# Optimization experiments

Measured on AMD Instinct MI355X. Metric: run time of the kernel, lower is better.

The kernel has to match this reference:

```python
import math
import jax
import jax.numpy as jnp
from jax import lax

D_MODEL = 1024
BATCH = 8
SEQ = 4096
DEPTH = 4

GRID_W = 64
CTX_LEN = 256
N_MIXERS = 2
HEAD_DIM = 64
RWKV_HEADS = D_MODEL // HEAD_DIM
DECAY_LORA = 64
AAA_LORA = 64
MV_LORA = 32
GATE_LORA = 160
N_MIX_COEF = 6
DIFF_HEADS = D_MODEL // (2 * HEAD_DIM)
D_FF = 4 * D_MODEL
Q_BLOCK = 128
ROPE_THETA = 10000.0
ROPE_PAIRS = HEAD_DIM // 4
NORM_EPS = 1e-6
SUBLN_EPS = 1e-5
GN_EPS = 64e-5
N_RWKV = (DEPTH + 1) // 2
N_DIFF = DEPTH // 2
N_VRES = N_RWKV - 1


def _rmsnorm(x, g, eps=NORM_EPS):
    xf = x.astype(jnp.float32)
    y = xf * lax.rsqrt(jnp.mean(jnp.square(xf), axis=-1, keepdims=True) + eps)
    return (y * g).astype(x.dtype)


def _modulate(h, shift, scale):
    return h * (1 + scale) + shift


def _sqrelu_mlp(h, w1, w2):
    return jnp.square(jax.nn.relu(h @ w1)) @ w2


def _rope_tables(L):
    rows = L // GRID_W
    row = jnp.repeat(jnp.arange(rows, dtype=jnp.int32), GRID_W)
    col = jnp.tile(jnp.arange(GRID_W, dtype=jnp.int32), rows)
    inv = ROPE_THETA ** (-jnp.arange(ROPE_PAIRS, dtype=jnp.float32) / ROPE_PAIRS)
    ang_r = row.astype(jnp.float32)[:, None] * inv[None, :]
    ang_c = col.astype(jnp.float32)[:, None] * inv[None, :]
    return (jnp.cos(ang_r), jnp.sin(ang_r), jnp.cos(ang_c), jnp.sin(ang_c))


def _rope_half(x, cos, sin):
    x1, x2 = jnp.split(x, 2, axis=-1)
    return jnp.concatenate([x1 * cos - x2 * sin, x1 * sin + x2 * cos], axis=-1)


def _rope2d(x, rope):
    cos_r, sin_r, cos_c, sin_c = rope
    xr, xc = jnp.split(x, 2, axis=-1)
    return jnp.concatenate([_rope_half(xr, cos_r, sin_r), _rope_half(xc, cos_c, sin_c)], axis=-1).astype(x.dtype)


def _token_shift(h):
    z = jnp.zeros_like(h[:, :1])
    prev = jnp.concatenate([z, h[:, :-1]], axis=1)
    nxt = jnp.concatenate([h[:, 1:], z], axis=1)
    return 0.5 * (prev + nxt) - h


def _rwkv_features(h, mix, w_rkv, w0, w1, w2, a0, a1, a2, g1, g2, k_k, k_a, vres):
    B, T, _ = h.shape
    xx = _token_shift(h)
    xr, xw, xk, xv, xa, xg = (h + xx * mix[m] for m in range(N_MIX_COEF))
    r, k, v = jnp.einsum('sbtd,sde->sbte', jnp.stack([xr, xk, xv]), w_rkv)
    decays = tuple(
        jnp.exp(-jnp.exp(-jax.nn.softplus(-(w0[d] + jnp.tanh(xw @ w1[d]) @ w2[d]).astype(jnp.float32)) - 0.5))
        for d in range(2))
    gates = tuple(jax.nn.sigmoid(xg @ g1[d]) @ g2[d] for d in range(2))
    a = jax.nn.sigmoid(a0 + (xa @ a1) @ a2)
    if vres is not None:
        v_first, v0, v1, v2 = vres
        v = v + (v_first - v) * jax.nn.sigmoid(v0 + (xv @ v1) @ v2)
    kk = (k * k_k).reshape(B, T, RWKV_HEADS, HEAD_DIM)
    inv_norm = lax.rsqrt(jnp.maximum(jnp.sum(jnp.square(kk.astype(jnp.float32)), -1, keepdims=True), 1e-24))
    kk = (kk * inv_norm.astype(kk.dtype)).reshape(B, T, D_MODEL)
    k = k * (1 + (a - 1) * k_a)
    return (r, k, v, kk, a, decays, gates)


def _wkv_scan(r, decay, k, v, a_vec, b_vec, s0, reverse):
    B, T, _ = r.shape

    def to_steps(t):
        return jnp.moveaxis(t.astype(jnp.float32).reshape(B, T, RWKV_HEADS, HEAD_DIM), 1, 0)

    def step(S, inp):
        r_t, w_t, k_t, v_t, a_t, b_t = inp
        sa = jnp.einsum('bhvk,bhk->bhv', S, a_t)
        S = S * w_t[:, :, None, :] + sa[..., None] * b_t[:, :, None, :] + v_t[..., None] * k_t[:, :, None, :]
        return S, jnp.einsum('bhvk,bhk->bhv', S, r_t)

    s_fin, o = lax.scan(step, s0, tuple(to_steps(t) for t in (r, decay, k, v, a_vec, b_vec)), reverse=reverse)
    return s_fin, jnp.moveaxis(o, 0, 1).reshape(B, T, D_MODEL)


def _group_norm(o, g, b):
    B, T, _ = o.shape
    oh = o.astype(jnp.float32).reshape(B, T, RWKV_HEADS, HEAD_DIM)
    mu = jnp.mean(oh, axis=-1, keepdims=True)
    var = jnp.mean(jnp.square(oh - mu), axis=-1, keepdims=True)
    on = ((oh - mu) * lax.rsqrt(var + GN_EPS)).reshape(B, T, D_MODEL)
    return on * g + b


def _rwkv_output(f, o_f, o_b, r_k, ln_g, ln_b, w_o):
    r, k, v, _, _, _, gates = f
    B, T, _ = r.shape
    hs = (B, T, RWKV_HEADS, HEAD_DIM)
    bonus = (jnp.sum((r * k).reshape(hs) * r_k, axis=-1, keepdims=True) * v.reshape(hs)).reshape(B, T, D_MODEL)
    y_f = (_group_norm(o_f, ln_g, ln_b).astype(r.dtype) + bonus) * gates[0]
    y_b = (_group_norm(o_b, ln_g, ln_b).astype(r.dtype) + bonus) * gates[1]
    return (y_f + y_b) @ w_o


def _scan_dir(f, d, s_init, reverse):
    r, k, v, kk, a, decays, _ = f
    return _wkv_scan(r, decays[d], k, v, -kk, kk * a, s_init, reverse)


def _rwkv_mixer(h_lat, h_ctx, feat_params, out_params, vres_lat, vres_ctx, need_ctx_out):
    f_ctx = _rwkv_features(h_ctx, *feat_params, vres_ctx)
    f_lat = _rwkv_features(h_lat, *feat_params, vres_lat)
    s0 = jnp.zeros((h_lat.shape[0], RWKV_HEADS, HEAD_DIM, HEAD_DIM), jnp.float32)
    s_cf, o_cf = _scan_dir(f_ctx, 0, s0, False)
    _, o_lf = _scan_dir(f_lat, 0, s_cf, False)
    s_cb, o_cb = _scan_dir(f_ctx, 1, s0, True)
    _, o_lb = _scan_dir(f_lat, 1, s_cb, True)
    y_lat = _rwkv_output(f_lat, o_lf.astype(h_lat.dtype), o_lb.astype(h_lat.dtype), *out_params)
    y_ctx = _rwkv_output(f_ctx, o_cf.astype(h_ctx.dtype), o_cb.astype(h_ctx.dtype), *out_params) if need_ctx_out else None
    return y_lat, y_ctx, f_lat[2], f_ctx[2]


def _diff_attention(h_lat, h_ctx, w_qkv, w_o, lq1, lk1, lq2, lk2, subln_g, lambda_init, rope, need_ctx_out):
    B, L, _ = h_lat.shape

    def project(h):
        T = h.shape[1]
        q, k, v = jnp.split(h @ w_qkv, 3, axis=-1)
        q = q.reshape(B, T, DIFF_HEADS, 2, HEAD_DIM).transpose(0, 2, 3, 1, 4)
        k = k.reshape(B, T, DIFF_HEADS, 2, HEAD_DIM).transpose(0, 2, 3, 1, 4)
        v = v.reshape(B, T, DIFF_HEADS, 2 * HEAD_DIM).transpose(0, 2, 1, 3)
        return q, k, v

    q_l, k_l, v_l = project(h_lat)
    _, k_c, v_c = project(h_ctx) if not need_ctx_out else (None, None, None)
    if need_ctx_out:
        q_c, k_c, v_c = project(h_ctx)
    q_l = _rope2d(q_l, rope)
    k_l = _rope2d(k_l, rope)
    lam = (jnp.exp(jnp.sum(lq1 * lk1).astype(jnp.float32)) - jnp.exp(jnp.sum(lq2 * lk2).astype(jnp.float32))
           + lambda_init)
    scale = HEAD_DIM ** -0.5

    def combine(s):
        p = jax.nn.softmax(s.astype(jnp.float32) * scale, axis=-1)
        return p[:, :, 0] - lam * p[:, :, 1]

    def head_out(o):
        T = o.shape[1]
        o = _rmsnorm(o, subln_g, SUBLN_EPS) * (1 - lambda_init)
        return o.reshape(B, T, D_MODEL) @ w_o

    k_all = jnp.concatenate([k_l, k_c], axis=3)
    v_all = jnp.concatenate([v_l, v_c], axis=2)
    nb = L // Q_BLOCK
    q_blocks = q_l.reshape(B, DIFF_HEADS, 2, nb, Q_BLOCK, HEAD_DIM).transpose(3, 0, 1, 2, 4, 5)

    def block(qb):
        a = combine(jnp.einsum('bhsqd,bhskd->bhsqk', qb, k_all))
        return jnp.einsum('bhqk,bhkv->bhqv', a.astype(v_all.dtype), v_all)

    o_l = lax.map(block, q_blocks)
    o_l = o_l.transpose(1, 0, 3, 2, 4).reshape(B, L, DIFF_HEADS, 2 * HEAD_DIM)
    y_lat = head_out(o_l)
    y_ctx = None
    if need_ctx_out:
        a_c = combine(jnp.einsum('bhsqd,bhskd->bhsqk', q_c, k_c))
        o_c = jnp.einsum('bhqk,bhkv->bhqv', a_c.astype(v_c.dtype), v_c).transpose(0, 2, 1, 3)
        y_ctx = head_out(o_c)
    return y_lat, y_ctx


def setup_inputs(seed: int = 0) -> dict:
    key = jax.random.key(seed)
    ks = iter(jax.random.split(key, 48))
    D = D_MODEL

    def nrm(shape, s):
        return jax.random.normal(next(ks), shape, jnp.float32) * s

    def uni(shape, lo, hi):
        return jax.random.uniform(next(ks), shape, jnp.float32, lo, hi)

    return {
        'x': nrm((BATCH, SEQ, D), 1.0),
        'c': nrm((BATCH, D), 1.0),
        'ctx': nrm((BATCH, CTX_LEN, D), 1.0),
        'c_ctx': nrm((D,), 1.0),
        'ada_w': nrm((DEPTH, D, 6 * D), 0.5 * D ** -0.5),
        'ada_b': nrm((DEPTH, 6 * D), 0.01),
        'norm_g': 1.0 + nrm((DEPTH, 2, D), 0.02),
        'final_g': 1.0 + nrm((D,), 0.02),
        'rw_mix': uni((N_RWKV, N_MIX_COEF, D), 0.0, 1.0),
        'rw_w_rkv': nrm((N_RWKV, 3, D, D), D ** -0.5),
        'rw_w0': uni((N_RWKV, 2, D), -6.0, -1.0),
        'rw_w1': nrm((N_RWKV, 2, D, DECAY_LORA), D ** -0.5),
        'rw_w2': nrm((N_RWKV, 2, DECAY_LORA, D), 0.1 * DECAY_LORA ** -0.5),
        'rw_a0': nrm((N_RWKV, D), 0.1),
        'rw_a1': nrm((N_RWKV, D, AAA_LORA), D ** -0.5),
        'rw_a2': nrm((N_RWKV, AAA_LORA, D), 0.1 * AAA_LORA ** -0.5),
        'rw_g1': nrm((N_RWKV, 2, D, GATE_LORA), D ** -0.5),
        'rw_g2': nrm((N_RWKV, 2, GATE_LORA, D), GATE_LORA ** -0.5),
        'rw_kk': 0.85 + nrm((N_RWKV, D), 0.02),
        'rw_ka': 1.0 + nrm((N_RWKV, D), 0.02),
        'rw_rk': nrm((N_RWKV, RWKV_HEADS, HEAD_DIM), 0.1),
        'rw_ln_g': 1.0 + nrm((N_RWKV, D), 0.02),
        'rw_ln_b': nrm((N_RWKV, D), 0.01),
        'rw_w_o': nrm((N_RWKV, D, D), D ** -0.5),
        'rw_v0': 1.0 + nrm((N_VRES, D), 0.02),
        'rw_v1': nrm((N_VRES, D, MV_LORA), D ** -0.5),
        'rw_v2': nrm((N_VRES, MV_LORA, D), 0.1 * MV_LORA ** -0.5),
        'da_w_qkv': nrm((N_DIFF, D, 3 * D), D ** -0.5),
        'da_w_o': nrm((N_DIFF, D, D), D ** -0.5),
        'da_lq1': nrm((N_DIFF, HEAD_DIM), 0.1),
        'da_lk1': nrm((N_DIFF, HEAD_DIM), 0.1),
        'da_lq2': nrm((N_DIFF, HEAD_DIM), 0.1),
        'da_lk2': nrm((N_DIFF, HEAD_DIM), 0.1),
        'da_subln_g': 1.0 + nrm((N_DIFF, 2 * HEAD_DIM), 0.02),
        'mlp_w1': nrm((DEPTH, D, D_FF), D ** -0.5),
        'mlp_w2': nrm((DEPTH, D_FF, D), D_FF ** -0.5),
    }


def reference(x, c, ctx, c_ctx, ada_w, ada_b, norm_g, final_g,
              rw_mix, rw_w_rkv, rw_w0, rw_w1, rw_w2, rw_a0, rw_a1, rw_a2,
              rw_g1, rw_g2, rw_kk, rw_ka, rw_rk, rw_ln_g, rw_ln_b, rw_w_o,
              rw_v0, rw_v1, rw_v2,
              da_w_qkv, da_w_o, da_lq1, da_lk1, da_lq2, da_lk2, da_subln_g,
              mlp_w1, mlp_w2):
    L = x.shape[1]
    rope = _rope_tables(L)
    xc = ctx
    v_first_lat = None
    v_first_ctx = None
    for i in range(DEPTH):
        last = i == DEPTH - 1
        mod_lat = (jax.nn.silu(c) @ ada_w[i] + ada_b[i])[:, None, :]
        mod_ctx = jax.nn.silu(c_ctx) @ ada_w[i] + ada_b[i]
# ... rest of the reference not shown
```

## Files before the change

### kernel.hip

```cpp
#include <hip/hip_runtime.h>
#include <hip/hip_cooperative_groups.h>
#include <cstdio>
namespace cg = cooperative_groups;

#define DI __device__ __forceinline__
typedef unsigned short bf16_t;
using bf16x8 = __attribute__((ext_vector_type(8))) short;
using f32x16 = __attribute__((ext_vector_type(16))) float;
typedef __bf16 bfv2 __attribute__((ext_vector_type(2)));
typedef float fv2 __attribute__((ext_vector_type(2)));
#define MFMA32(a, b, c) __builtin_amdgcn_mfma_f32_32x32x16_bf16((a), (b), (c), 0, 0, 0)

constexpr int D = 1024, NB = 8, SL = 4096, CL = 256;
constexpr int NLAT = NB * SL, NCTX = NB * CL, NTOK = NLAT + NCTX;
constexpr int HROWS = NTOK / 2;
constexpr int TK = SL + CL;
constexpr size_t MiB = 1048576;
constexpr size_t OFF_W = 0, OFF_XC = 36 * MiB, OFF_MODS = 44 * MiB, OFF_MISC = 45 * MiB, OFF_VF = 46 * MiB, OFF_TR = 114 * MiB;
constexpr size_t W_RKV = 0;
constexpr size_t W_L1 = W_RKV + 3072ull * 2048;
constexpr size_t W_W2 = W_L1 + 640ull * 2048;
constexpr size_t W_A2 = W_W2 + 2ull * 65536;
constexpr size_t W_G2 = W_A2 + 65536;
constexpr size_t W_V2 = W_G2 + 2ull * 196608;
// ... 317 lines not shown
#pragma unroll
      for (int r = 0; r < 16; r++)
        es[(wm * 64 + mi * 32 + (r & 3) + 8 * (r >> 2) + 4 * (lane >> 5)) * EST + wn * 64 + ni * 32 + (lane & 31)] = acc[mi][ni][r];
}
#define EPI8_BEGIN                                                                   \
  {                                                                                  \
    float* es = (float*)smem;                                                        \
    acc_to_lds(acc, es);                                                             \
    __syncthreads();                                                                 \
    for (int pass = 0; pass < 8; pass++) {                                           \
      const int row = pass * 16 + (tidx >> 4), col = (tidx & 15) * 8;  \
      const float4 e_va = *(const float4*)(es + row * EST + col);                    \
      const float4 e_vb = *(const float4*)(es + row * EST + col + 4);                \
      float v[8] = {e_va.x, e_va.y, e_va.z, e_va.w, e_vb.x, e_vb.y, e_vb.z, e_vb.w};
#define EPI8_END                                                                     \
    }                                                                                \
    __syncthreads();                                                                 \
  }
DI uint4 pack8(const float (&v)[8]) { return make_uint4(pack2(v[0], v[1]), pack2(v[2], v[3]), pack2(v[4], v[5]), pack2(v[6], v[7])); }
DI void unpack8(const uint4 u, float (&v)[8]) {
  v[0] = lo_bf(u.x); v[1] = hi_bf(u.x); v[2] = lo_bf(u.y); v[3] = hi_bf(u.y); v[4] = lo_bf(u.z); v[5] = hi_bf(u.z); v[6] = lo_bf(u.w); v[7] = hi_bf(u.w);
}
DI void resid_update(float* xp, const float* gate, const float (&v)[8]) {
  float4 x0 = *(const float4*)xp, x1 = *(const float4*)(xp + 4);
  const float4 g0 = *(const float4*)gate, g1 = *(const float4*)(gate + 4);
  x0.x += g0.x * v[0]; x0.y += g0.y * v[1]; x0.z += g0.z * v[2]; x0.w += g0.w * v[3];
  x1.x += g1.x * v[4]; x1.y += g1.y * v[5]; x1.z += g1.z * v[6]; x1.w += g1.w * v[7];
  *(float4*)xp = x0; *(float4*)(xp + 4) = x1;
}

DI void phase_t1(const P& p, char* smem) {
  const int tidx = opaque_tid();
  const bf16_t* HX = (const bf16_t*)(p.ws + OFF_TR + TR_HX);
  const bf16_t* WL1 = (const bf16_t*)(p.ws + OFF_W) + W_L1;
  bf16_t* T1 = (bf16_t*)(p.ws + OFF_TR + TR_T1);
  for (int t = blockIdx.x; t < 136 * 5; t += gridDim.x) {
    const int nt = t % 5, lt = t / 5;
    f32x16 acc[2][2];
    gemm_mainloop(HX + (size_t)lt * 128 * 2048, 2048, WL1 + (size_t)nt * 128 * 2048, 2048, 2048, smem, acc);
    EPI8_BEGIN
      const int c = nt * 128 + col;
      if (c < 128) {
#pragma unroll
        for (int e = 0; e < 8; e++) v[e] = tanhf(v[e]);
      } else if (c >= 192 && c < 576) {
#pragma unroll
        for (int e = 0; e < 8; e++) v[e] = sigmoidf_(v[e]);
      }
      *(uint4*)(T1 + (size_t)(lt * 128 + row) * 640 + c) = pack8(v);
    EPI8_END
  }
}

DI void phase_feat(const P& p, int layer, int hf, char* smem) {
  const int tidx = opaque_tid();
  const int j = layer / 2;
  const bf16_t* W = (const bf16_t*)(p.ws + OFF_W);
  const bf16_t* HX = (const bf16_t*)(p.ws + OFF_TR + TR_HX);
  const bf16_t* T1 = (const bf16_t*)(p.ws + OFF_TR + TR_T1);
  bf16_t* VF = (bf16_t*)(p.ws + OFF_VF);
  for (int t = blockIdx.x; t < 136 * 24; t += gridDim.x) {
    const int mg = t / (8 * 24), rem = t % (8 * 24);
    const int nt = rem / 8, lt = mg * 8 + (rem % 8);
    const int s = nt / 8, n0 = (nt % 8) * 128;
    const int gt = half_gtile(hf, lt);
    f32x16 acc[2][2];
    bf16_t* outp = (bf16_t*)(p.ws + OFF_TR + (s == 0 ? TR_R : (s == 1 ? TR_K : TR_V)));
    if (s == 2 && j > 0) {
      gemm_mainloop(T1 + (size_t)lt * 128 * 640 + 576, 640, W + W_V2 + (size_t)n0 * 64, 64, 64, smem, acc);
      const float* v0 = p.rw_v0 + (size_t)(j - 1) * 1024;
      EPI8_BEGIN
        const int c = n0 + col;
#pragma unroll
        for (int e = 0; e < 8; e++) v[e] = sigmoidf_(v0[c + e] + v[e]);
        *(uint4*)(outp + (size_t)(lt * 128 + row) * 1024 + c) = pack8(v);
      EPI8_END
    }
    gemm_mainloop(HX + (size_t)lt * 128 * 2048, 2048, W + W_RKV + ((size_t)s * 1024 + n0) * 2048, 2048, 2048, smem, acc);
    if (s < 2) {
      EPI8_BEGIN
        *(uint4*)(outp + (size_t)(lt * 128 + row) * 1024 + n0 + col) = pack8(v);
      EPI8_END
    } else if (j == 0) {
      EPI8_BEGIN
        const uint4 u = pack8(v);
        *(uint4*)(outp + (size_t)(lt * 128 + row) * 1024 + n0 + col) = u;
        *(uint4*)(VF + (size_t)(gt * 128 + row) * 1024 + n0 + col) = u;
      EPI8_END
    } else {
      EPI8_BEGIN
        const size_t oi = (size_t)(lt * 128 + row) * 1024 + n0 + col;
        float sg[8], vf[8];
        unpack8(*(const uint4*)(outp + oi), sg);
        unpack8(*(const uint4*)(VF + (size_t)(gt * 128 + row) * 1024 + n0 + col), vf);
#pragma unroll
        for (int e = 0; e < 8; e++) v[e] = v[e] + (vf[e] - v[e]) * sg[e];
        *(uint4*)(outp + oi) = pack8(v);
      EPI8_END
    }
  }
  for (int t = blockIdx.x; t < 136 * 40; t += gridDim.x) {
    const int lt = t / 40, nt = t % 40;
    const int s = nt / 8, n0 = (nt % 8) * 128;
    f32x16 acc[2][2];
    if (s == 0) {
      gemm_mainloop(T1 + (size_t)lt * 128 * 640 + 128, 640, W + W_A2 + (size_t)n0 * 64, 64, 64, smem, acc);
      bf16_t* outp = (bf16_t*)(p.ws + OFF_TR + TR_A);
      const float* a0 = p.rw_a0 + (size_t)j * 1024;
      EPI8_BEGIN
#pragma unroll
        for (int e = 0; e < 8; e++) v[e] = sigmoidf_(a0[n0 + col + e] + v[e]);
        *(uint4*)(outp + (size_t)(lt * 128 + row) * 1024 + n0 + col) = pack8(v);
      EPI8_END
    } else if (s < 3) {
      const int d = s - 1;
      gemm_mainloop(T1 + (size_t)lt * 128 * 640 + d * 64, 640, W + W_W2 + (size_t)d * 65536 + (size_t)n0 * 64, 64, 64, smem, acc);
      bf16_t* outp = (bf16_t*)(p.ws + OFF_TR + (d ? TR_WL1 : TR_WL0));
      const float* w0 = p.rw_w0 + ((size_t)j * 2 + d) * 1024;
      EPI8_BEGIN
#pragma unroll
        for (int e = 0; e < 8; e++) {
          const float z = -(w0[n0 + col + e] + v[e]);
          const float sp = fmaxf(z, 0.f) + log1pf(__expf(-fabsf(z)));
          v[e] = -__expf(-sp - 0.5f);
        }
        *(uint4*)(outp + (size_t)(lt * 128 + row) * 1024 + n0 + col) = pack8(v);
      EPI8_END
    } else {
      const int d = s - 3;
      gemm_mainloop(T1 + (size_t)lt * 128 * 640 + 192 + d * 192, 640, W + W_G2 + (size_t)d * 196608 + (size_t)n0 * 192, 192, 192, smem, acc);
      bf16_t* outp = (bf16_t*)(p.ws + OFF_TR + (d ? TR_G1 : TR_G0));
      EPI8_BEGIN
        *(uint4*)(outp + (size_t)(lt * 128 + row) * 1024 + n0 + col) = pack8(v);
      EPI8_END
    }
  }
}

DI int scan_row(int bl, int dir, int pos) {
  if (pos < CL) { int t = dir ? (CL - 1 - pos) : pos; return 16384 + bl * CL + t; }
  int t = pos - CL; if (dir) t = SL - 1 - t;
  return bl * SL + t;
}

DI void phase_scan(const P& p, int layer, char* smem) {
  const int tidx = opaque_tid();
  const int j = layer / 2;
  const int tid = tidx;
  const bf16_t* R = (const bf16_t*)(p.ws + OFF_TR + TR_R);
  const bf16_t* Kx = (const bf16_t*)(p.ws + OFF_TR + TR_K);
  const bf16_t* V = (const bf16_t*)(p.ws + OFF_TR + TR_V);
  const bf16_t* Aa = (const bf16_t*)(p.ws + OFF_TR + TR_A);
  float* sbuf = (float*)smem;
  constexpr int BUFF = 5 * 16 * 64 + 256;
  float* obuf = sbuf + 2 * BUFF;
  const int ss = tid >> 4, c4 = tid & 15;
  const int rl = tid >> 4, cg = tid & 15;
  for (int item = blockIdx.x; item < 512; item += gridDim.x) {
    const int q = item & 3, dir = (item >> 2) & 1, head = (item >> 3) & 15, bl = item >> 7;
    const bf16_t* WL = (const bf16_t*)(p.ws + OFF_TR + (dir ? TR_WL1 : TR_WL0));
    bf16_t* O = (bf16_t*)(p.ws + OFF_TR + TR_HX) + (dir ? (size_t)HROWS * 1024 : 0);
    const int ch = head * 64 + c4 * 4;
    const float4 kkw = *(const float4*)(p.rw_kk + (size_t)j * 1024 + ch);
    const float4 kaw = *(const float4*)(p.rw_ka + (size_t)j * 1024 + ch);
    float S0 = 0.f, S1 = 0.f, S2 = 0.f, S3 = 0.f;
    uint2 gr_, gk_, ga_, gw_, gv_;
    gv_ = make_uint2(0, 0);
    auto issue = [&](int chunk) {
      const size_t ro = (size_t)scan_row(bl, dir, chunk * 16 + ss) * 1024;
      gr_ = *(const uint2*)(R + ro + ch); gk_ = *(const uint2*)(Kx + ro + ch);
      ga_ = *(const uint2*)(Aa + ro + ch); gw_ = *(const uint2*)(WL + ro + ch);
      if (c4 < 4) gv_ = *(const uint2*)(V + ro + head * 64 + q * 16 + c4 * 4);
    };
    auto stage = [&](int buf) {
      float* sb = sbuf + buf * BUFF;
      float r0 = lo_bf(gr_.x), r1 = hi_bf(gr_.x), r2 = lo_bf(gr_.y), r3 = hi_bf(gr_.y);
      float k0 = lo_bf(gk_.x), k1 = hi_bf(gk_.x), k2 = lo_bf(gk_.y), k3 = hi_bf(gk_.y);
      float a0 = lo_bf(ga_.x), a1 = hi_bf(ga_.x), a2 = lo_bf(ga_.y), a3 = hi_bf(ga_.y);
      float w0 = lo_bf(gw_.x), w1 = hi_bf(gw_.x), w2 = lo_bf(gw_.y), w3 = hi_bf(gw_.y);
      float u0 = k0 * kkw.x, u1 = k1 * kkw.y, u2 = k2 * kkw.z, u3 = k3 * kkw.w;
      float sq = rowsum16(u0 * u0 + u1 * u1 + u2 * u2 + u3 * u3);
      float inv = rsqrtf(fmaxf(sq, 1e-24f));
      u0 *= inv; u1 *= inv; u2 *= inv; u3 *= inv;
      const int o = ss * 64 + c4 * 4;
      *(float4*)(sb + 0 * 1024 + o) = make_float4(__expf(w0), __expf(w1), __expf(w2), __expf(w3));
      *(float4*)(sb + 1 * 1024 + o) = make_float4(k0 * (1.f + (a0 - 1.f) * kaw.x), k1 * (1.f + (a1 - 1.f) * kaw.y), k2 * (1.f + (a2 - 1.f) * kaw.z), k3 * (1.f + (a3 - 1.f) * kaw.w));
      *(float4*)(sb + 2 * 1024 + o) = make_float4(-u0, -u1, -u2, -u3);
      *(float4*)(sb + 3 * 1024 + o) = make_float4(u0 * a0, u1 * a1, u2 * a2, u3 * a3);
      *(float4*)(sb + 4 * 1024 + o) = make_float4(r0, r1, r2, r3);
      if (c4 < 4) *(float4*)(sb + 5 * 1024 + ss * 16 + c4 * 4) = make_float4(lo_bf(gv_.x), hi_bf(gv_.x), lo_bf(gv_.y), hi_bf(gv_.y));
    };
    __syncthreads();
    issue(0);
    stage(0);
    __syncthreads();
    constexpr int NCH = TK / 16;
    for (int chunk = 0; chunk < NCH; chunk++) {
      const int buf = chunk & 1;
      if (chunk + 1 < NCH) issue(chunk + 1);
      __builtin_amdgcn_sched_barrier(0);
      const float* sb = sbuf + buf * BUFF;
      float* ob = obuf + buf * 256;
#pragma unroll
      for (int s = 0; s < 16; s++) {
        const float4 w4 = *(const float4*)(sb + 0 * 1024 + s * 64 + cg * 4);
        const float4 k4 = *(const float4*)(sb + 1 * 1024 + s * 64 + cg * 4);
        const float4 n4 = *(const float4*)(sb + 2 * 1024 + s * 64 + cg * 4);
        const float4 b4 = *(const float4*)(sb + 3 * 1024 + s * 64 + cg * 4);
        const float4 r4 = *(const float4*)(sb + 4 * 1024 + s * 64 + cg * 4);
        const float vv = sb[5 * 1024 + s * 16 + rl];
        float sa = S0 * n4.x + S1 * n4.y + S2 * n4.z + S3 * n4.w;
        sa = rowsum16(sa);
        S0 = S0 * w4.x + (sa * b4.x + vv * k4.x);
        S1 = S1 * w4.y + (sa * b4.y + vv * k4.y);
        S2 = S2 * w4.z + (sa * b4.z + vv * k4.z);
        S3 = S3 * w4.w + (sa * b4.w + vv * k4.w);
        float o = S0 * r4.x + S1 * r4.y + S2 * r4.z + S3 * r4.w;
        o = rowsum16(o);
        if (cg == 0) ob[s * 16 + rl] = o;
      }
      __builtin_amdgcn_sched_barrier(0);
      if (chunk + 1 < NCH) stage(buf ^ 1);
      __syncthreads();
      {
        const int s = tid >> 4, rr = tid & 15;
        const size_t ro = (size_t)scan_row(bl, dir, chunk * 16 + s) * 1024;
        O[ro + head * 64 + q * 16 + rr] = f2bf(ob[s * 16 + rr]);
      }
    }
  }
}

DI void phase_combine(const P& p, int layer) {
  const int tidx = opaque_tid();
  const int j = layer / 2;
  const bf16_t* Of = (const bf16_t*)(p.ws + OFF_TR + TR_HX);
  const bf16_t* Ob = Of + (size_t)HROWS * 1024;
  const bf16_t* R = (const bf16_t*)(p.ws + OFF_TR + TR_R);
  const bf16_t* Kx = (const bf16_t*)(p.ws + OFF_TR + TR_K);
  const bf16_t* V = (const bf16_t*)(p.ws + OFF_TR + TR_V);
  const bf16_t* Aa = (const bf16_t*)(p.ws + OFF_TR + TR_A);
  bf16_t* G0 = (bf16_t*)(p.ws + OFF_TR + TR_G0);
  const bf16_t* G1 = (const bf16_t*)(p.ws + OFF_TR + TR_G1);
  const size_t total = (size_t)HROWS * 128;
  for (size_t i = (size_t)blockIdx.x * 256 + tidx; i < total; i += (size_t)gridDim.x * 256) {
    const int c0 = (int)(i & 127) * 8;
    const size_t off = (i >> 7) * 1024 + c0;
    const uint4 uof = *(const uint4*)(Of + off), uob = *(const uint4*)(Ob + off), ur = *(const uint4*)(R + off), uk = *(const uint4*)(Kx + off);
    const uint4 ua = *(const uint4*)(Aa + off), uv = *(const uint4*)(V + off), ug0 = *(const uint4*)(G0 + off), ug1 = *(const uint4*)(G1 + off);
    const unsigned aof[4] = {uof.x, uof.y, uof.z, uof.w}, aob[4] = {uob.x, uob.y, uob.z, uob.w}, ar[4] = {ur.x, ur.y, ur.z, ur.w}, ak[4] = {uk.x, uk.y, uk.z, uk.w};
    const unsigned aa[4] = {ua.x, ua.y, ua.z, ua.w}, av[4] = {uv.x, uv.y, uv.z, uv.w}, ag0[4] = {ug0.x, ug0.y, ug0.z, ug0.w}, ag1[4] = {ug1.x, ug1.y, ug1.z, ug1.w};
    const float* ka = p.rw_ka + (size_t)j * 1024 + c0;
    const float* rk = p.rw_rk + (size_t)j * 1024 + c0;
    const float* lg = p.rw_ln_g + (size_t)j * 1024 + c0;
    const float* lb = p.rw_ln_b + (size_t)j * 1024 + c0;
    float of[8], obv[8];
    float sf = 0.f, sf2 = 0.f, sb = 0.f, sb2 = 0.f, br = 0.f;
#pragma unroll
    for (int e = 0; e < 8; e++) {
      const int w = e >> 1;
      of[e] = (e & 1) ? hi_bf(aof[w]) : lo_bf(aof[w]);
      obv[e] = (e & 1) ? hi_bf(aob[w]) : lo_bf(aob[w]);
      const float r = (e & 1) ? hi_bf(ar[w]) : lo_bf(ar[w]);
      const float k = (e & 1) ? hi_bf(ak[w]) : lo_bf(ak[w]);
      const float a = (e & 1) ? hi_bf(aa[w]) : lo_bf(aa[w]);
      sf += of[e]; sf2 += of[e] * of[e]; sb += obv[e]; sb2 += obv[e] * obv[e];
      br += r * k * (1.f + (a - 1.f) * ka[e]) * rk[e];
    }
#pragma unroll
    for (int o = 1; o < 8; o <<= 1) { sf += __shfl_xor(sf, o); sf2 += __shfl_xor(sf2, o); sb += __shfl_xor(sb, o); sb2 += __shfl_xor(sb2, o); br += __shfl_xor(br, o); }
    const float muf = sf * (1.f / 64.f), mub = sb * (1.f / 64.f);
    const float rsf = rsqrtf(fmaxf(sf2 * (1.f / 64.f) - muf * muf, 0.f) + 64e-5f);
    const float rsb = rsqrtf(fmaxf(sb2 * (1.f / 64.f) - mub * mub, 0.f) + 64e-5f);
    float y[8];
#pragma unroll
    for (int e = 0; e < 8; e++) {
      const int w = e >> 1;
      const float v = (e & 1) ? hi_bf(av[w]) : lo_bf(av[w]);
      const float g0 = (e & 1) ? hi_bf(ag0[w]) : lo_bf(ag0[w]);
      const float g1 = (e & 1) ? hi_bf(ag1[w]) : lo_bf(ag1[w]);
      const float bonus = br * v;
      y[e] = ((of[e] - muf) * rsf * lg[e] + lb[e] + bonus) * g0 + ((obv[e] - mub) * rsb * lg[e] + lb[e] + bonus) * g1;
    }
    *(uint4*)(G0 + off) = make_uint4(pack2(y[0], y[1]), pack2(y[2], y[3]), pack2(y[4], y[5]), pack2(y[6], y[7]));
  }
}

DI void phase_rw_out(const P& p, int layer, int hf, char* smem) {
  const int tidx = opaque_tid();
  const bf16_t* Y = (const bf16_t*)(p.ws + OFF_TR + TR_G0);
  const bf16_t* WO = (const bf16_t*)(p.ws + OFF_W) + W_WO;
  const int nlt = (layer == 3) ? 128 : 136;
  for (int t = blockIdx.x; t < nlt * 8; t += gridDim.x) {
    const int lt = t / 8, n0 = (t % 8) * 128;
    const int gt = half_gtile(hf, lt);
    f32x16 acc[2][2];
    gemm_mainloop(Y + (size_t)lt * 128 * 1024, 1024, WO + (size_t)n0 * 1024, 1024, 1024, smem, acc);
    const float* gate = mods_ptr(p, layer, mod_row(gt * 128)) + 2048 + n0;
    float* xr = resid_row(p, gt * 128) + n0;
    EPI8_BEGIN
      resid_update(xr + (size_t)row * D + col, gate + col, v);
    EPI8_END
  }
}

DI void phase_mlp1(const P& p, int layer, char* smem) {
  const int tidx = opaque_tid();
  const bf16_t* H2 = (const bf16_t*)(p.ws + OFF_TR + TR_H2);
  const bf16_t* W1 = (const bf16_t*)(p.ws + OFF_W) + W_M1;
  bf16_t* HID = (bf16_t*)(p.ws + OFF_TR + TR_HID);
  const int nmt = (layer == 3) ? 256 : 272;
  const int ngrp = nmt / 16;
  for (int t = blockIdx.x; t < nmt * 32; t += gridDim.x) {
    const int mg = t / (16 * 32), rem = t % (16 * 32);
    const int nt = rem / 16, gt = mg * 16 + (rem % 16);
    (void)ngrp;
    f32x16 acc[2][2];
    gemm_mainloop(H2 + (size_t)gt * 128 * 1024, 1024, W1 + (size_t)nt * 128 * 1024, 1024, 1024, smem, acc);
    EPI8_BEGIN
#pragma unroll
      for (int e = 0; e < 8; e++) { const float rl = fmaxf(v[e], 0.f); v[e] = rl * rl; }
      *(uint4*)(HID + (size_t)(gt * 128 + row) * 4096 + nt * 128 + col) = pack8(v);
    EPI8_END
  }
}
DI void phase_mlp2(const P& p, int layer, char* smem) {
  const int tidx = opaque_tid();
  const bf16_t* HID = (const bf16_t*)(p.ws + OFF_TR + TR_HID);
  const bf16_t* W2 = (const bf16_t*)(p.ws + OFF_W) + W_M2;
  const int nmt = (layer == 3) ? 256 : 272;
  for (int t = blockIdx.x; t < nmt * 8; t += gridDim.x) {
    const int gt = t / 8, n0 = (t % 8) * 128;
    f32x16 acc[2][2];
    gemm_mainloop(HID + (size_t)gt * 128 * 4096, 4096, W2 + (size_t)n0 * 4096, 4096, 4096, smem, acc);
    const float* gate = mods_ptr(p, layer, mod_row(gt * 128)) + 5120 + n0;
    float* xr = resid_row(p, gt * 128) + n0;
    EPI8_BEGIN
      resid_update(xr + (size_t)row * D + col, gate + col, v);
    EPI8_END
  }
}

DI void phase_qkv(const P& p, char* smem) {
  const int tidx = opaque_tid();
  const bf16_t* H = (const bf16_t*)(p.ws + OFF_TR + TR_H);
  const bf16_t* WQ = (const bf16_t*)(p.ws + OFF_W) + W_QKV;
  bf16_t* Q = (bf16_t*)(p.ws + OFF_TR + TR_Q);
  bf16_t* Kb = (bf16_t*)(p.ws + OFF_TR + TR_KK);
  bf16_t* VT = (bf16_t*)(p.ws + OFF_TR + TR_VT);
  const float* cosT = (const float*)(p.ws + OFF_MISC);
  const float* sinT = cosT + 1024;
  for (int t = blockIdx.x; t < 272 * 24; t += gridDim.x) {
    const int mg = t / (16 * 24), rem = t % (16 * 24);
    const int nt = rem / 16, gt = mg * 16 + (rem % 16);
    f32x16 acc[2][2];
    gemm_mainloop(H + (size_t)gt * 128 * 1024, 1024, WQ + (size_t)nt * 128 * 1024, 1024, 1024, smem, acc);
    const bool lat = gt < 256;
    const int b = lat ? gt / 32 : (gt - 256) / 2;
    const int t0 = lat ? (gt % 32) * 128 : (gt - 256) % 2 * 128;
    const int tq0 = lat ? t0 : SL + t0;
    const int typ = nt / 8, h = nt % 8;
    if (typ < 2) {
      bf16_t* dst = typ == 0 ? Q : Kb;
      const float qs = typ == 0 ? 0.125f * 1.44269504088896f : 1.f;
      EPI8_BEGIN
        const int sidx = col >> 6, d0 = col & 63;
        if (lat) {
          const float4 pa = *(const float4*)(es + row * EST + (col ^ 16));
          const float4 pb = *(const float4*)(es + row * EST + (col ^ 16) + 4);
          const float pr[8] = {pa.x, pa.y, pa.z, pa.w, pb.x, pb.y, pb.z, pb.w};
          const int tt = t0 + row;
          const int pos = (d0 < 32) ? (tt >> 6) : (tt & 63);
          const float4 ca = *(const float4*)(cosT + pos * 16 + (d0 & 8)), cb = *(const float4*)(cosT + pos * 16 + (d0 & 8) + 4);
          const float4 sa = *(const float4*)(sinT + pos * 16 + (d0 & 8)), sb = *(const float4*)(sinT + pos * 16 + (d0 & 8) + 4);
          const float cs[8] = {ca.x, ca.y, ca.z, ca.w, cb.x, cb.y, cb.z, cb.w};
          const float sn[8] = {sa.x, sa.y, sa.z, sa.w, sb.x, sb.y, sb.z, sb.w};
          const float sgn = (d0 & 16) ? 1.f : -1.f;
#pragma unroll
          for (int e = 0; e < 8; e++) v[e] = v[e] * cs[e] + sgn * pr[e] * sn[e];
        }
#pragma unroll
// ... 416 lines not shown
```

Before: 14.70 ms.

## Give each scan thread two value rows and defer output reductions through LDS

The RWKV-7 scan phase now assigns 32 value rows per work item instead of 16, halving the item count, so each thread carries two state rows in packed float2 registers and shares the staged decay/key/a/r loads across both. The per-step output rowsum shuffle is replaced by writing partial sums to a padded LDS buffer and reducing them every 8 steps, with the store to global folded into the loop. LDS reads for the next step are software-prefetched into registers. This cuts shuffle and LDS traffic per useful state update but halves the parallel work items (256) and raises register pressure, which may leave CUs idle if the grid is large.

```diff
diff --git a/kernel.hip b/kernel.hip
--- a/kernel.hip
+++ b/kernel.hip
@@ -493,81 +493,109 @@
   const bf16_t* V = (const bf16_t*)(p.ws + OFF_TR + TR_V);
   const bf16_t* Aa = (const bf16_t*)(p.ws + OFF_TR + TR_A);
   float* sbuf = (float*)smem;
-  constexpr int BUFF = 5 * 16 * 64 + 256;
-  float* obuf = sbuf + 2 * BUFF;
+  constexpr int BUFF = 5 * 16 * 64 + 512;
+  constexpr int POP = 144;
+  float* pobuf = sbuf + 2 * BUFF;
   const int ss = tid >> 4, c4 = tid & 15;
   const int rl = tid >> 4, cg = tid & 15;
-  for (int item = blockIdx.x; item < 512; item += gridDim.x) {
-    const int q = item & 3, dir = (item >> 2) & 1, head = (item >> 3) & 15, bl = item >> 7;
+  for (int item = blockIdx.x; item < 256; item += gridDim.x) {
+    const int q2 = item & 1, dir = (item >> 1) & 1, head = (item >> 2) & 15, bl = item >> 6;
     const bf16_t* WL = (const bf16_t*)(p.ws + OFF_TR + (dir ? TR_WL1 : TR_WL0));
     bf16_t* O = (bf16_t*)(p.ws + OFF_TR + TR_HX) + (dir ? (size_t)HROWS * 1024 : 0);
     const int ch = head * 64 + c4 * 4;
     const float4 kkw = *(const float4*)(p.rw_kk + (size_t)j * 1024 + ch);
     const float4 kaw = *(const float4*)(p.rw_ka + (size_t)j * 1024 + ch);
-    float S0 = 0.f, S1 = 0.f, S2 = 0.f, S3 = 0.f;
+    fv2 SA01 = {0.f, 0.f}, SA23 = {0.f, 0.f}, SB01 = {0.f, 0.f}, SB23 = {0.f, 0.f};
     uint2 gr_, gk_, ga_, gw_, gv_;
     gv_ = make_uint2(0, 0);
-    auto issue = [&](int chunk) {
-      const size_t ro = (size_t)scan_row(bl, dir, chunk * 16 + ss) * 1024;
-      gr_ = *(const uint2*)(R + ro + ch); gk_ = *(const uint2*)(Kx + ro + ch);
-      ga_ = *(const uint2*)(Aa + ro + ch); gw_ = *(const uint2*)(WL + ro + ch);
-      if (c4 < 4) gv_ = *(const uint2*)(V + ro + head * 64 + q * 16 + c4 * 4);
-    };
-    auto stage = [&](int buf) {
-      float* sb = sbuf + buf * BUFF;
-      float r0 = lo_bf(gr_.x), r1 = hi_bf(gr_.x), r2 = lo_bf(gr_.y), r3 = hi_bf(gr_.y);
-      float k0 = lo_bf(gk_.x), k1 = hi_bf(gk_.x), k2 = lo_bf(gk_.y), k3 = hi_bf(gk_.y);
-      float a0 = lo_bf(ga_.x), a1 = hi_bf(ga_.x), a2 = lo_bf(ga_.y), a3 = hi_bf(ga_.y);
-      float w0 = lo_bf(gw_.x), w1 = hi_bf(gw_.x), w2 = lo_bf(gw_.y), w3 = hi_bf(gw_.y);
-      float u0 = k0 * kkw.x, u1 = k1 * kkw.y, u2 = k2 * kkw.z, u3 = k3 * kkw.w;
-      float sq = rowsum16(u0 * u0 + u1 * u1 + u2 * u2 + u3 * u3);
-      float inv = rsqrtf(fmaxf(sq, 1e-24f));
-      u0 *= inv; u1 *= inv; u2 *= inv; u3 *= inv;
-      const int o = ss * 64 + c4 * 4;
-      *(float4*)(sb + 0 * 1024 + o) = make_float4(__expf(w0), __expf(w1), __expf(w2), __expf(w3));
-      *(float4*)(sb + 1 * 1024 + o) = make_float4(k0 * (1.f + (a0 - 1.f) * kaw.x), k1 * (1.f + (a1 - 1.f) * kaw.y), k2 * (1.f + (a2 - 1.f) * kaw.z), k3 * (1.f + (a3 - 1.f) * kaw.w));
-      *(float4*)(sb + 2 * 1024 + o) = make_float4(-u0, -u1, -u2, -u3);
-      *(float4*)(sb + 3 * 1024 + o) = make_float4(u0 * a0, u1 * a1, u2 * a2, u3 * a3);
-      *(float4*)(sb + 4 * 1024 + o) = make_float4(r0, r1, r2, r3);
-      if (c4 < 4) *(float4*)(sb + 5 * 1024 + ss * 16 + c4 * 4) = make_float4(lo_bf(gv_.x), hi_bf(gv_.x), lo_bf(gv_.y), hi_bf(gv_.y));
-    };
+#define SC_ISSUE(chunk_)                                                                   \
+    {                                                                                      \
+      const size_t ro = (size_t)scan_row(bl, dir, (chunk_) * 16 + ss) * 1024;              \
+      gr_ = *(const uint2*)(R + ro + ch); gk_ = *(const uint2*)(Kx + ro + ch);             \
+      ga_ = *(const uint2*)(Aa + ro + ch); gw_ = *(const uint2*)(WL + ro + ch);            \
+      if (c4 < 8) gv_ = *(const uint2*)(V + ro + head * 64 + q2 * 32 + c4 * 4);            \
+    }
+#define SC_STAGE(buf_)                                                                     \
+    {                                                                                      \
+      float* sb_ = sbuf + (buf_) * BUFF;                                                   \
+      float r0 = lo_bf(gr_.x), r1 = hi_bf(gr_.x), r2 = lo_bf(gr_.y), r3 = hi_bf(gr_.y);    \
+      float k0 = lo_bf(gk_.x), k1 = hi_bf(gk_.x), k2 = lo_bf(gk_.y), k3 = hi_bf(gk_.y);    \
+      float a0 = lo_bf(ga_.x), a1 = hi_bf(ga_.x), a2 = lo_bf(ga_.y), a3 = hi_bf(ga_.y);    \
+      float w0 = lo_bf(gw_.x), w1 = hi_bf(gw_.x), w2 = lo_bf(gw_.y), w3 = hi_bf(gw_.y);    \
+      float u0 = k0 * kkw.x, u1 = k1 * kkw.y, u2 = k2 * kkw.z, u3 = k3 * kkw.w;            \
+      float sq = rowsum16(u0 * u0 + u1 * u1 + u2 * u2 + u3 * u3);                          \
+      float inv = rsqrtf(fmaxf(sq, 1e-24f));                                               \
+      u0 *= inv; u1 *= inv; u2 *= inv; u3 *= inv;                                          \
+      const int o_ = ss * 64 + c4 * 4;                                                     \
+      *(float4*)(sb_ + 0 * 1024 + o_) = make_float4(__expf(w0), __expf(w1), __expf(w2), __expf(w3)); \
+      *(float4*)(sb_ + 1 * 1024 + o_) = make_float4(k0 * (1.f + (a0 - 1.f) * kaw.x), k1 * (1.f + (a1 - 1.f) * kaw.y), k2 * (1.f + (a2 - 1.f) * kaw.z), k3 * (1.f + (a3 - 1.f) * kaw.w)); \
+      *(float4*)(sb_ + 2 * 1024 + o_) = make_float4(-u0, -u1, -u2, -u3);                   \
+      *(float4*)(sb_ + 3 * 1024 + o_) = make_float4(u0 * a0, u1 * a1, u2 * a2, u3 * a3);   \
+      *(float4*)(sb_ + 4 * 1024 + o_) = make_float4(r0, r1, r2, r3);                       \
+      if (c4 < 8) *(float4*)(sb_ + 5 * 1024 + ss * 32 + c4 * 4) = make_float4(lo_bf(gv_.x), hi_bf(gv_.x), lo_bf(gv_.y), hi_bf(gv_.y)); \
+    }
     __syncthreads();
-    issue(0);
-    stage(0);
+    SC_ISSUE(0);
+    SC_STAGE(0);
     __syncthreads();
     constexpr int NCH = TK / 16;
+    float* po_wa = pobuf + rl * POP + cg;
+    float* po_wb = pobuf + (rl + 16) * POP + cg;
+    const float* po_r = pobuf + (rl + 16 * (cg >> 3)) * POP + (cg & 7) * 16;
     for (int chunk = 0; chunk < NCH; chunk++) {
       const int buf = chunk & 1;
-      if (chunk + 1 < NCH) issue(chunk + 1);
+      if (chunk + 1 < NCH) SC_ISSUE(chunk + 1);
       __builtin_amdgcn_sched_barrier(0);
-      const float* sb = sbuf + buf * BUFF;
-      float* ob = obuf + buf * 256;
+      const float* sb = sbuf + buf * BUFF + cg * 4;
+      const float* sv = sbuf + buf * BUFF + 5 * 1024 + rl;
+      float4 w4 = *(const float4*)(sb + 0 * 1024), k4 = *(const float4*)(sb + 1 * 1024), n4 = *(const float4*)(sb + 2 * 1024);
+      float4 b4 = *(const float4*)(sb + 3 * 1024), r4 = *(const float4*)(sb + 4 * 1024);
+      float va = sv[0], vb = sv[16];
 #pragma unroll
       for (int s = 0; s < 16; s++) {
-        const float4 w4 = *(const float4*)(sb + 0 * 1024 + s * 64 + cg * 4);
-        const float4 k4 = *(const float4*)(sb + 1 * 1024 + s * 64 + cg * 4);
-        const float4 n4 = *(const float4*)(sb + 2 * 1024 + s * 64 + cg * 4);
-        const float4 b4 = *(const float4*)(sb + 3 * 1024 + s * 64 + cg * 4);
-        const float4 r4 = *(const float4*)(sb + 4 * 1024 + s * 64 + cg * 4);
-        const float vv = sb[5 * 1024 + s * 16 + rl];
-        float sa = S0 * n4.x + S1 * n4.y + S2 * n4.z + S3 * n4.w;
-        sa = rowsum16(sa);
-        S0 = S0 * w4.x + (sa * b4.x + vv * k4.x);
-        S1 = S1 * w4.y + (sa * b4.y + vv * k4.y);
-        S2 = S2 * w4.z + (sa * b4.z + vv * k4.z);
-        S3 = S3 * w4.w + (sa * b4.w + vv * k4.w);
-        float o = S0 * r4.x + S1 * r4.y + S2 * r4.z + S3 * r4.w;
-        o = rowsum16(o);
-        if (cg == 0) ob[s * 16 + rl] = o;
+        float4 w4n = w4, k4n = k4, n4n = n4, b4n = b4, r4n = r4;
+        float van = va, vbn = vb;
+        if (s + 1 < 16) {
+          w4n = *(const float4*)(sb + 0 * 1024 + (s + 1) * 64); k4n = *(const float4*)(sb + 1 * 1024 + (s + 1) * 64);
+          n4n = *(const float4*)(sb + 2 * 1024 + (s + 1) * 64); b4n = *(const float4*)(sb + 3 * 1024 + (s + 1) * 64);
+          r4n = *(const float4*)(sb + 4 * 1024 + (s + 1) * 64); van = sv[(s + 1) * 32]; vbn = sv[(s + 1) * 32 + 16];
+        }
+        const fv2 w01 = {w4.x, w4.y}, w23 = {w4.z, w4.w}, k01 = {k4.x, k4.y}, k23 = {k4.z, k4.w}, n01 = {n4.x, n4.y}, n23 = {n4.z, n4.w};
+        const fv2 b01 = {b4.x, b4.y}, b23 = {b4.z, b4.w}, r01 = {r4.x, r4.y}, r23 = {r4.z, r4.w};
+        const fv2 va2 = {va, va}, vb2 = {vb, vb};
+        const fv2 vka01 = va2 * k01, vka23 = va2 * k23, vkb01 = vb2 * k01, vkb23 = vb2 * k23;
+        fv2 ppa = SA01 * n01, ppb = SB01 * n01;
+        ppa = __builtin_elementwise_fma(SA23, n23, ppa);
+        ppb = __builtin_elementwise_fma(SB23, n23, ppb);
+        float saa = ppa.x + ppa.y, sab = ppb.x + ppb.y;
+        saa = ror_add<8>(saa); sab = ror_add<8>(sab);
+        saa = ror_add<4>(saa); sab = ror_add<4>(sab);
+        saa = ror_add<2>(saa); sab = ror_add<2>(sab);
+        saa = ror_add<1>(saa); sab = ror_add<1>(sab);
+        const fv2 saa2 = {saa, saa}, sab2 = {sab, sab};
+        const fv2 ta01 = __builtin_elementwise_fma(saa2, b01, vka01), ta23 = __builtin_elementwise_fma(saa2, b23, vka23);
+        const fv2 tb01 = __builtin_elementwise_fma(sab2, b01, vkb01), tb23 = __builtin_elementwise_fma(sab2, b23, vkb23);
+        SA01 = __builtin_elementwise_fma(SA01, w01, ta01);
+        SA23 = __builtin_elementwise_fma(SA23, w23, ta23);
+        SB01 = __builtin_elementwise_fma(SB01, w01, tb01);
+        SB23 = __builtin_elementwise_fma(SB23, w23, tb23);
+        fv2 qa = SA01 * r01, qb = SB01 * r01;
+        qa = __builtin_elementwise_fma(SA23, r23, qa);
+        qb = __builtin_elementwise_fma(SB23, r23, qb);
+        po_wa[(s & 7) * 16] = qa.x + qa.y;
+        po_wb[(s & 7) * 16] = qb.x + qb.y;
+        w4 = w4n; k4 = k4n; n4 = n4n; b4 = b4n; r4 = r4n; va = van; vb = vbn;
+        __builtin_amdgcn_sched_barrier(0);
+        if ((s & 7) == 7) {
+          const float4 p0 = *(const float4*)(po_r), p1 = *(const float4*)(po_r + 4), p2 = *(const float4*)(po_r + 8), p3 = *(const float4*)(po_r + 12);
+          const float ov = ((p0.x + p0.y) + (p0.z + p0.w)) + ((p1.x + p1.y) + (p1.z + p1.w)) + ((p2.x + p2.y) + (p2.z + p2.w)) + ((p3.x + p3.y) + (p3.z + p3.w));
+          const size_t ro = (size_t)scan_row(bl, dir, chunk * 16 + (s & 8) + (cg & 7)) * 1024;
+          O[ro + head * 64 + q2 * 32 + rl + 16 * (cg >> 3)] = f2bf(ov);
+          __builtin_amdgcn_sched_barrier(0);
+        }
       }
-      __builtin_amdgcn_sched_barrier(0);
-      if (chunk + 1 < NCH) stage(buf ^ 1);
+      if (chunk + 1 < NCH) SC_STAGE(buf ^ 1);
       __syncthreads();
-      {
-        const int s = tid >> 4, rr = tid & 15;
-        const size_t ro = (size_t)scan_row(bl, dir, chunk * 16 + s) * 1024;
-        O[ro + head * 64 + q * 16 + rr] = f2bf(ob[s * 16 + rr]);
-      }
     }
   }
 }
```

After: 13.94 ms. 1.05x faster.
